# Kernel optimization log

Hardware: AMD Instinct MI355X
Metric: run time of the kernel (lower is better)

The kernel has to match this reference:

```python
"""One inference step (4 trunk layers) of a hybrid decoder: parallel short gated
convolution branch and RG-LRU branch merged by per-channel sigmoid gates, with a
dense SwiGLU channel mixer and sandwich RMSNorm around every sub-layer.

Inputs:
  x_prompt      (BATCH, SEQ, D_MODEL)          new prompt sequences, positions 0..SEQ-1
  x_sample      (DEC_BATCH, DEC_SEQ, D_MODEL)  new tokens, positions PAST_LEN..PAST_LEN+DEC_SEQ-1
  state_conv_a  (DEPTH, DEC_BATCH, CONV_A_W-1, D_A)  last 2 rows of the gated conv input C*(W_in x)
  state_conv_b  (DEPTH, DEC_BATCH, CONV_B_W-1, D_B)  last 3 rows of the RG-LRU conv input
  state_lru_h   (DEPTH, DEC_BATCH, D_B)              RG-LRU hidden state
  + weights (stacked over DEPTH)
Returns tuple:
  (y_prompt (BATCH, SEQ, D_MODEL),
   y_sample (DEC_BATCH, DEC_SEQ, D_MODEL),
   new_conv_a_prompt (DEPTH, BATCH, CONV_A_W-1, D_A),
   new_conv_b_prompt (DEPTH, BATCH, CONV_B_W-1, D_B),
   new_lru_h_prompt  (DEPTH, BATCH, D_B),
   new_conv_a_sample (DEPTH, DEC_BATCH, CONV_A_W-1, D_A),
   new_conv_b_sample (DEPTH, DEC_BATCH, CONV_B_W-1, D_B),
   new_lru_h_sample  (DEPTH, DEC_BATCH, D_B))
"""
import jax, jax.numpy as jnp
from jax import lax

D_MODEL = 2048
BATCH = 4
SEQ = 2048
DEPTH = 4
DEC_BATCH = 128
DEC_SEQ = 4

D_A = D_MODEL // 2
D_B = D_MODEL
CONV_A_W = 3
CONV_B_W = 4
N_BLOCKS = 16
BLOCK = D_B // N_BLOCKS
C_LRU = 8.0
FFN_HIDDEN = -(-8 * D_MODEL // (3 * 256)) * 256
EPS = 1e-6
IN_COLS = 3 * D_A + 2 * D_B + 2 * D_MODEL
SPLITS = [D_A, 2 * D_A, 3 * D_A, 3 * D_A + D_B, 3 * D_A + 2 * D_B, 3 * D_A + 2 * D_B + D_MODEL]


def rms_norm(x, g):
    xf = x.astype(jnp.float32)
    var = jnp.mean(xf * xf, axis=-1, keepdims=True)
    return (xf * lax.rsqrt(var + EPS) * g.astype(jnp.float32)).astype(x.dtype)


def causal_dwconv(u, buf, w):
    """Causal depthwise conv. u (B,T,C), buf (B,W-1,C) past rows, w (W,C).
    Returns y (B,T,C) and the last W-1 input rows (B,W-1,C)."""
    width = w.shape[0]
    t = u.shape[1]
    full = jnp.concatenate([buf.astype(u.dtype), u], axis=1)
    y = full[:, 0:t] * w[0]
    for k in range(1, width):
        y = y + full[:, k:k + t] * w[k]
    return y, full[:, full.shape[1] - (width - 1):]


def block_diag(x, w, b):
    xb = x.reshape(x.shape[0], x.shape[1], N_BLOCKS, BLOCK)
    y = jnp.einsum('bthi,hij->bthj', xb, w)
    return y.reshape(x.shape) + b


def rg_lru(x, h0, w_r, b_r, w_i, b_i, lam):
    """h_t = a_t h_{t-1} + sqrt(1-a_t^2) (i_t x_t), a_t = sigmoid(lam)^(C r_t)."""
    r = jax.nn.sigmoid(block_diag(x, w_r, b_r).astype(jnp.float32))
    i = jax.nn.sigmoid(block_diag(x, w_i, b_i).astype(jnp.float32))
    log_a = C_LRU * r * jax.nn.log_sigmoid(lam.astype(jnp.float32))
    a = jnp.exp(log_a)
    mult = jnp.sqrt(-jnp.expm1(2.0 * log_a))
    b = mult * i * x.astype(jnp.float32)
    b = b.at[:, 0].add(a[:, 0] * h0.astype(jnp.float32))

    def combine(left, right):
        a1, b1 = left
        a2, b2 = right
        return a1 * a2, a2 * b1 + b2

    _, h = lax.associative_scan(combine, (a, b), axis=1)
    return h.astype(x.dtype), h[:, -1].astype(h0.dtype)


def hybrid_layer(x, buf_a, buf_b, h0, w_in, conv_a_w, w_out_a, conv_b_w, conv_b_bias,
                 w_r, b_r, w_i, b_i, lam, w_out_b, w_o, g_pre_mix, g_post_mix,
                 g_pre_ffn, g_post_ffn, w_gate_up, w_down):
    u = rms_norm(x, g_pre_mix)
    proj = jnp.einsum('btd,dp->btp', u, w_in)
    a_bg, a_cg, a_x, b_x, b_gate, gate_a, gate_b = jnp.split(proj, SPLITS, axis=-1)
    conv_out, new_a = causal_dwconv(a_cg * a_x, buf_a, conv_a_w)
    y_a = jnp.einsum('btc,cd->btd', a_bg * conv_out, w_out_a)
    xb, new_b = causal_dwconv(b_x, buf_b, conv_b_w)
    xb = xb + conv_b_bias
    h_seq, h_last = rg_lru(xb, h0, w_r, b_r, w_i, b_i, lam)
    y_b = jnp.einsum('btc,cd->btd', h_seq * jax.nn.gelu(b_gate), w_out_b)
    merged = jax.nn.sigmoid(gate_a) * y_a + jax.nn.sigmoid(gate_b) * y_b
    mix = jnp.einsum('btd,de->bte', merged, w_o)
    x = x + rms_norm(mix, g_post_mix)
    v = rms_norm(x, g_pre_ffn)
    gu = jnp.einsum('btd,df->btf', v, w_gate_up)
    g, up = jnp.split(gu, 2, axis=-1)
    f = jnp.einsum('btf,fd->btd', jax.nn.silu(g) * up, w_down)
    x = x + rms_norm(f, g_post_ffn)
    return x, new_a, new_b, h_last


def setup_inputs(seed: int = 0) -> dict:
    key = jax.random.key(seed)
    ks = jax.random.split(key, 24)
    nrm = lambda k, shape, s: jax.random.normal(k, shape, jnp.float32) * s
    u = jax.random.uniform(ks[10], (DEPTH, D_B), jnp.float32, 0.9, 0.999)
    p = u ** (1.0 / C_LRU)
    lam = jnp.log(p) - jnp.log1p(-p)
    return {
        "x_prompt": nrm(ks[0], (BATCH, SEQ, D_MODEL), 1.0),
        "x_sample": nrm(ks[1], (DEC_BATCH, DEC_SEQ, D_MODEL), 1.0),
        "state_conv_a": nrm(ks[2], (DEPTH, DEC_BATCH, CONV_A_W - 1, D_A), 1.0),
        "state_conv_b": nrm(ks[3], (DEPTH, DEC_BATCH, CONV_B_W - 1, D_B), 1.0),
        "state_lru_h": nrm(ks[4], (DEPTH, DEC_BATCH, D_B), 0.5),
        "w_in": nrm(ks[5], (DEPTH, D_MODEL, IN_COLS), D_MODEL ** -0.5),
        "conv_a_w": nrm(ks[6], (DEPTH, CONV_A_W, D_A), CONV_A_W ** -0.5),
        "w_out_a": nrm(ks[7], (DEPTH, D_A, D_MODEL), D_A ** -0.5),
        "conv_b_w": nrm(ks[8], (DEPTH, CONV_B_W, D_B), CONV_B_W ** -0.5),
        "conv_b_bias": nrm(ks[9], (DEPTH, D_B), 0.02),
        "w_r": nrm(ks[11], (DEPTH, N_BLOCKS, BLOCK, BLOCK), BLOCK ** -0.5),
        "b_r": nrm(ks[12], (DEPTH, D_B), 0.02),
        "w_i": nrm(ks[13], (DEPTH, N_BLOCKS, BLOCK, BLOCK), BLOCK ** -0.5),
        "b_i": nrm(ks[14], (DEPTH, D_B), 0.02),
        "lru_lambda": lam,
        "w_out_b": nrm(ks[15], (DEPTH, D_B, D_MODEL), D_B ** -0.5),
        "w_o": nrm(ks[16], (DEPTH, D_MODEL, D_MODEL), D_MODEL ** -0.5),
        "norm_pre_mix": 1.0 + nrm(ks[17], (DEPTH, D_MODEL), 0.02),
        "norm_post_mix": 1.0 + nrm(ks[18], (DEPTH, D_MODEL), 0.02),
        "norm_pre_ffn": 1.0 + nrm(ks[19], (DEPTH, D_MODEL), 0.02),
        "norm_post_ffn": 1.0 + nrm(ks[20], (DEPTH, D_MODEL), 0.02),
        "w_gate_up": nrm(ks[21], (DEPTH, D_MODEL, 2 * FFN_HIDDEN), D_MODEL ** -0.5),
        "w_down": nrm(ks[22], (DEPTH, FFN_HIDDEN, D_MODEL), FFN_HIDDEN ** -0.5),
    }


def reference(x_prompt, x_sample, state_conv_a, state_conv_b, state_lru_h, w_in, conv_a_w,
              w_out_a, conv_b_w, conv_b_bias, w_r, b_r, w_i, b_i, lru_lambda, w_out_b, w_o,
              norm_pre_mix, norm_post_mix, norm_pre_ffn, norm_post_ffn, w_gate_up, w_down):
    bp = x_prompt.shape[0]
    dt = x_prompt.dtype
    zero_a = jnp.zeros((bp, CONV_A_W - 1, D_A), dt)
    zero_b = jnp.zeros((bp, CONV_B_W - 1, D_B), dt)
    zero_h = jnp.zeros((bp, D_B), state_lru_h.dtype)
    xp, xs = x_prompt, x_sample
    pa, pb, ph, sa, sb, sh = [], [], [], [], [], []
    for l in range(DEPTH):
        w = (w_in[l], conv_a_w[l], w_out_a[l], conv_b_w[l], conv_b_bias[l], w_r[l], b_r[l],
             w_i[l], b_i[l], lru_lambda[l], w_out_b[l], w_o[l], norm_pre_mix[l],
             norm_post_mix[l], norm_pre_ffn[l], norm_post_ffn[l], w_gate_up[l], w_down[l])
        xp, na, nb, nh = hybrid_layer(xp, zero_a, zero_b, zero_h, *w)
        pa.append(na); pb.append(nb); ph.append(nh)
        xs, na, nb, nh = hybrid_layer(xs, state_conv_a[l], state_conv_b[l], state_lru_h[l], *w)
        sa.append(na); sb.append(nb); sh.append(nh)
    return (xp, xs, jnp.stack(pa), jnp.stack(pb), jnp.stack(ph),
            jnp.stack(sa), jnp.stack(sb), jnp.stack(sh))
```

## Files before the change

### kernel.hip

```cpp
#include <hip/hip_runtime.h>
#include <cstdio>
#include <cstdint>

#ifndef MK_PER_PHASE
#define MK_PER_PHASE 0
#endif

constexpr int DM = 2048, DA = 1024, DB = 2048, FF = 5632, NL = 4;
constexpr int MPR = 8192, MSA = 512, M = MPR + MSA;
constexpr int TSEQ = 2048, NB = 4, NS = 128;
constexpr int NIN = 11264;
constexpr int PP = 10240;
constexpr int C_CX = 0, C_ABG = 1024, C_BX = 2048, C_BG = 4096, C_GA = 6144, C_GB = 8192;
constexpr int ZP = 3072;
constexpr float EPS = 1e-6f;
constexpr int NCH = 32, CHL = 64;

constexpr size_t MiB = 1u << 20;
constexpr size_t WS_CTL = 0, CTL_ZERO_BYTES = 64 * 1024;
constexpr size_t WL_IN = 0, WL_AB = 44 * MiB, WL_O = 56 * MiB, WL_GU = 64 * MiB, WL_DN = 108 * MiB, WL_RI = 130 * MiB, WL_STRIDE = 131 * MiB;
constexpr size_t WS_W = 1 * MiB;
constexpr size_t WS_U = WS_W + NL * WL_STRIDE;
constexpr size_t WS_V = WS_U + 34 * MiB;
constexpr size_t WS_PROJ = WS_V + 34 * MiB;
// ... 406 lines not shown
__device__ __forceinline__ unsigned xb_xcc_id() { return (unsigned)__builtin_amdgcn_s_getreg((3 << 11) | 20) & 0xFu; }
#define XB_SPIN(cond, bar) do { unsigned _sp = 0; while (cond) { __builtin_amdgcn_s_sleep(1); \
    if ((++_sp & 255u) == 0u) { if (xb_ld(&(bar)[XB_TMO])) break; if (_sp > XB_SPIN_CAP) { atomicAdd(&(bar)[XB_TMO], 1u); break; } } } } while (0)

struct XcdBarrier {
    unsigned* bar; unsigned x;
    volatile LAS unsigned* st;
};
__device__ __forceinline__ XcdBarrier xcd_barrier_post(unsigned* bar, volatile LAS unsigned* st) {
    XcdBarrier b; b.bar = bar; b.x = xb_xcc_id(); b.st = st;
    if (threadIdx.x == 0) (void)xb_add(&bar[XB_XCNT(b.x)], 1u);
    return b;
}
__device__ __forceinline__ void xcd_barrier_complete(unsigned* bar, unsigned x, unsigned& nloc, unsigned& nx) {
    const unsigned G = gridDim.x * gridDim.y * gridDim.z;
    unsigned sum, cnt, mine, sp = 0u;
    for (;;) {
        sum = 0u; cnt = 0u; mine = 0u;
#pragma unroll
        for (unsigned j = 0; j < 16; ++j) { const unsigned c = xb_ld(&bar[XB_XCNT(j)]); sum += c; cnt += (c > 0u) ? 1u : 0u; mine = (j == x) ? c : mine; }
        if (sum == G) break;
        __builtin_amdgcn_s_sleep(1);
        if ((++sp & 255u) == 0u) { if (xb_ld(&bar[XB_TMO])) break; if (sp > XB_SPIN_CAP) { atomicAdd(&bar[XB_TMO], 1u); break; } }
    }
    nloc = mine > 0u ? mine : 1u; nx = cnt > 0u ? cnt : 1u;
}
__device__ __forceinline__ void xcd_barrier(const XcdBarrier& b) {
    asm volatile("s_waitcnt vmcnt(0)" ::: "memory");
    __syncthreads();
    if (threadIdx.x == 0) {
        unsigned* bar = b.bar;
        __builtin_amdgcn_s_waitcnt(0);
        unsigned nloc = b.st[0], nx = b.st[1];
        if (nloc == 0u) { xcd_barrier_complete(bar, b.x, nloc, nx); b.st[0] = nloc; b.st[1] = nx; }
        const unsigned old = xb_add(&bar[XB_XSUB(b.x)], 1u);
        const unsigned gen = old / nloc;
        if (old + 1u == (gen + 1u) * nloc) {
            __builtin_amdgcn_fence(__ATOMIC_RELEASE, "agent");
            asm volatile("s_waitcnt vmcnt(0)" ::: "memory");
            const unsigned og = xb_add(&bar[XB_TOP], 1u);
            const unsigned tg = og / nx;
            if (og + 1u == (tg + 1u) * nx) xb_add(&bar[XB_TOPGEN], 1u);
            else XB_SPIN(xb_ld(&bar[XB_TOPGEN]) == tg, bar);
            __builtin_amdgcn_fence(__ATOMIC_ACQUIRE, "agent");
            xb_add(&bar[XB_XGEN(b.x)], 1u);
            asm volatile("s_waitcnt vmcnt(0)" ::: "memory");
        } else {
            XB_SPIN(xb_ld(&bar[XB_XGEN(b.x)]) == gen, bar);
            __builtin_amdgcn_fence(__ATOMIC_ACQUIRE, "agent");
            asm volatile("s_waitcnt vmcnt(0)" ::: "memory");
        }
    }
    __syncthreads();
}

constexpr int CW_BAR = 4096;
constexpr int PPL = 10;
struct Args { const float* in[23]; float* out; unsigned char* ws; int ph_lo, ph_hi; };
typedef const Args __attribute__((address_space(4)))* KArgs;
__device__ __forceinline__ KArgs kargs() { KArgs p = (KArgs)__builtin_amdgcn_kernarg_segment_ptr(); asm volatile("" : "+s"(p)); return p; }
enum { I_XP = 0, I_XS, I_SCA, I_SCB, I_SH, I_WIN, I_CAW, I_WOA, I_CBW, I_CBB, I_WR, I_BR, I_WI, I_BI, I_LAM, I_WOB, I_WO, I_NPM, I_NQM, I_NPF, I_NQF, I_WGU, I_WDN };

__device__ __forceinline__ float wave_sum(float v) {
#pragma unroll
    for (int o = 1; o < 64; o <<= 1) v += __shfl_xor(v, o);
    return v;
}

struct TrDesc { const float* W; const float* gk; bf16* WT; int Np, k0, n0, ldk, drow, dk; };
__device__ __forceinline__ void tr_load(const TrDesc& d, f32x4 (&va)[8], f32x4 (&vb)[8], f32x2 (&gg)[8], int lane) {
    const int lc = lane & 15, lr = lane >> 4;
#pragma unroll
    for (int i = 0; i < 8; ++i) { const int kk = 2 * (lr + 4 * i); const float* p = d.W + (size_t)(d.k0 + kk) * d.Np + d.n0 + 4 * lc;
        va[i] = *(const GAS f32x4*)p; vb[i] = *(const GAS f32x4*)(p + d.Np); }
#pragma unroll
    for (int i = 0; i < 8; ++i) { gg[i] = (f32x2){1.f, 1.f}; if (d.gk) gg[i] = *(const GAS f32x2*)(d.gk + d.k0 + 2 * (lr + 4 * i)); }
}
__device__ __forceinline__ void tr_store(const TrDesc& d, f32x4 (&va)[8], f32x4 (&vb)[8], const f32x2 (&gg)[8], LAS unsigned* T, int lane) {
    const int lc = lane & 15, lr = lane >> 4;
#pragma unroll
    for (int i = 0; i < 8; ++i) { va[i] = va[i] * gg[i].x; vb[i] = vb[i] * gg[i].y; }
#pragma unroll
    for (int i = 0; i < 8; ++i) { LAS unsigned* t = T + (lr + 4 * i) * 66 + 4 * lc;
        v2u a; a.x = pk2(va[i][0], vb[i][0]); a.y = pk2(va[i][1], vb[i][1]); v2u b; b.x = pk2(va[i][2], vb[i][2]); b.y = pk2(va[i][3], vb[i][3]);
        *(LAS v2u*)t = a; *(LAS v2u*)(t + 2) = b; }
    LDS_WAIT(); asm volatile("" ::: "memory");
    const int c = lane & 7;
#pragma unroll
    for (int j = 0; j < 8; ++j) { const int nn = (lane >> 3) + 8 * j; const LAS unsigned* sp = T + (4 * c) * 66 + nn;
        v4u o; o.x = sp[0]; o.y = sp[66]; o.z = sp[132]; o.w = sp[198];
        *(GAS v4u*)(d.WT + (size_t)(d.drow + nn) * d.ldk + d.dk + d.k0 + 8 * c) = o; }
    LDS_WAIT(); asm volatile("" ::: "memory");
}
__device__ __forceinline__ int map_in(int n) {
    if (n < 1024) return 2048 + n;
    if (n < 2048) { const int q = n - 1024; return 256 * (q >> 7) + (q & 127); }
    if (n < 3072) { const int q = n - 2048; return 256 * (q >> 7) + 128 + (q & 127); }
    if (n < 7168) return n;
    if (n < 9216) { const int q = n - 7168; return 7168 + 256 * (q >> 7) + (q & 127); }
    { const int q = n - 9216; return 7168 + 256 * (q >> 7) + 128 + (q & 127); }
}
__device__ __forceinline__ int map_gu(int n) {
    if (n < FF) return 256 * (n >> 7) + (n & 127);
    const int q = n - FF; return 256 * (q >> 7) + 128 + (q & 127);
}
constexpr int IT_IN = (DM / 64) * (NIN / 64), IT_OA = (DA / 64) * (DM / 64), IT_OB = (DB / 64) * (DM / 64), IT_O = (DM / 64) * (DM / 64), IT_GU = IT_IN, IT_DN = (FF / 64) * (DM / 64), IT_R = 16 * 4;
constexpr int IT_LAYER = IT_IN + IT_OA + IT_OB + IT_O + IT_GU + IT_DN + 2 * IT_R;

__device__ __forceinline__ TrDesc conv_desc(KArgs args, unsigned char* ws, int it) {
    const int l = it / IT_LAYER; int r = it - l * IT_LAYER;
    unsigned char* wl = ws + WS_W + (size_t)l * WL_STRIDE;
    TrDesc d; d.gk = nullptr; d.dk = 0; int kb, nb;
    if (r < IT_IN) { kb = r / (NIN / 64); nb = r % (NIN / 64); d.W = args->in[I_WIN] + (size_t)l * DM * NIN; d.Np = NIN; d.WT = (bf16*)(wl + WL_IN); d.ldk = DM; d.drow = map_in(64 * nb); d.gk = args->in[I_NPM] + (size_t)l * DM; }
    else if ((r -= IT_IN) < IT_OA) { kb = r / (DM / 64); nb = r % (DM / 64); d.W = args->in[I_WOA] + (size_t)l * DA * DM; d.Np = DM; d.WT = (bf16*)(wl + WL_AB); d.ldk = ZP; d.drow = 64 * nb; }
    else if ((r -= IT_OA) < IT_OB) { kb = r / (DM / 64); nb = r % (DM / 64); d.W = args->in[I_WOB] + (size_t)l * DB * DM; d.Np = DM; d.WT = (bf16*)(wl + WL_AB); d.ldk = ZP; d.drow = 64 * nb; d.dk = DA; }
    else if ((r -= IT_OB) < IT_O) { kb = r / (DM / 64); nb = r % (DM / 64); d.W = args->in[I_WO] + (size_t)l * DM * DM; d.Np = DM; d.WT = (bf16*)(wl + WL_O); d.ldk = DM; d.drow = 64 * nb; }
    else if ((r -= IT_O) < IT_GU) { kb = r / (NIN / 64); nb = r % (NIN / 64); d.W = args->in[I_WGU] + (size_t)l * DM * NIN; d.Np = NIN; d.WT = (bf16*)(wl + WL_GU); d.ldk = DM; d.drow = map_gu(64 * nb); d.gk = args->in[I_NPF] + (size_t)l * DM; }
    else if ((r -= IT_GU) < IT_DN) { kb = r / (DM / 64); nb = r % (DM / 64); d.W = args->in[I_WDN] + (size_t)l * FF * DM; d.Np = DM; d.WT = (bf16*)(wl + WL_DN); d.ldk = FF; d.drow = 64 * nb; }
    else { r -= IT_DN; const int isI = r >= IT_R; if (isI) r -= IT_R; const int hh = r >> 2; kb = (r >> 1) & 1; nb = r & 1;
        d.W = args->in[isI ? I_WI : I_WR] + (size_t)(l * 16 + hh) * 128 * 128; d.Np = 128; d.WT = (bf16*)(wl + WL_RI); d.ldk = 128; d.drow = hh * 256 + (isI ? 128 : 0) + 64 * nb; }
    d.k0 = 64 * kb; d.n0 = 64 * nb;
    return d;
}

__device__ __forceinline__ void thin_row(const bf16* yrow, const float* xin, bf16* xb, float* outf, float* rs, const float* g1, int lane) {
    f32x4 x[8];
    if (yrow) {
        f32x4 y[8]; float s = 0.f;
#pragma unroll
        for (int j = 0; j < 8; ++j) { const v2u w = ((const GAS v2u*)yrow)[lane + 64 * j]; y[j] = (f32x4){pg8::bflo(w.x), pg8::bfhi(w.x), pg8::bflo(w.y), pg8::bfhi(w.y)}; }
#pragma unroll
        for (int j = 0; j < 8; ++j) { const v2u w = ((const GAS v2u*)xb)[lane + 64 * j]; x[j] = (f32x4){pg8::bflo(w.x), pg8::bfhi(w.x), pg8::bflo(w.y), pg8::bfhi(w.y)}; }
#pragma unroll
        for (int j = 0; j < 8; ++j) s += (y[j].x * y[j].x + y[j].y * y[j].y) + (y[j].z * y[j].z + y[j].w * y[j].w);
        const float r1 = 1.0f / sqrtf(wave_sum(s) * (1.0f / DM) + EPS);
#pragma unroll
        for (int j = 0; j < 8; ++j) { const f32x4 g = ((const GAS f32x4*)g1)[lane + 64 * j]; x[j] += y[j] * r1 * g; }
    } else {
#pragma unroll
        for (int j = 0; j < 8; ++j) x[j] = ((const GAS f32x4*)xin)[lane + 64 * j];
    }
    if (outf) {
#pragma unroll
        for (int j = 0; j < 8; ++j) ((GAS f32x4*)outf)[lane + 64 * j] = x[j];
    } else {
        float s = 0.f;
#pragma unroll
        for (int j = 0; j < 8; ++j) { s += (x[j].x * x[j].x + x[j].y * x[j].y) + (x[j].z * x[j].z + x[j].w * x[j].w);
            v2u w; w.x = pk2(x[j].x, x[j].y); w.y = pk2(x[j].z, x[j].w); ((GAS v2u*)xb)[lane + 64 * j] = w; }
        const float r2 = 1.0f / sqrtf(wave_sum(s) * (1.0f / DM) + EPS);
        if (lane == 0) *rs = r2;
    }
}
__device__ __forceinline__ void convert_items(KArgs args, unsigned char* ws, LAS unsigned* T, int lo, int hi, int gw, int NGW, int lane, int K1 = (1 << 20), int gwf = -1, int NGWf = 1) {
    f32x4 a0[8], b0[8], a1[8], b1[8]; f32x2 g0[8], g1[8]; TrDesc d0 = {}, d1 = {};
    auto item = [&](int k) { return k < K1 ? lo + gw + k * NGW : (gwf >= 0 ? lo + K1 * NGW + gwf + (k - K1) * NGWf : hi); };
    int k = 0, it = item(0);
    if (it < hi) { d0 = conv_desc(args, ws, it); tr_load(d0, a0, b0, g0, lane); }
    while (it < hi) {
        int nx = item(k + 1);
        if (nx < hi) { d1 = conv_desc(args, ws, nx); tr_load(d1, a1, b1, g1, lane); }
        tr_store(d0, a0, b0, g0, T, lane);
        it = nx; ++k; if (it >= hi) break;
        nx = item(k + 1);
        if (nx < hi) { d0 = conv_desc(args, ws, nx); tr_load(d0, a0, b0, g0, lane); }
        tr_store(d1, a1, b1, g1, T, lane);
        it = nx; ++k;
    }
}
struct ThinIn { v2u y[8], x[8]; };
__device__ __forceinline__ void thin_load(ThinIn& I, const bf16* yrow, const bf16* xb, int lane) {
#pragma unroll
    for (int j = 0; j < 8; ++j) I.y[j] = ((const GAS v2u*)yrow)[lane + 64 * j];
#pragma unroll
    for (int j = 0; j < 8; ++j) I.x[j] = ((const GAS v2u*)xb)[lane + 64 * j];
}
__device__ __forceinline__ void thin_fin(const ThinIn& I, const f32x4 (&g)[8], bf16* xb, float* outf, float* rs, int lane) {
    f32x4 x[8], y[8]; float s = 0.f;
#pragma unroll
    for (int j = 0; j < 8; ++j) { y[j] = (f32x4){pg8::bflo(I.y[j].x), pg8::bfhi(I.y[j].x), pg8::bflo(I.y[j].y), pg8::bfhi(I.y[j].y)};
        x[j] = (f32x4){pg8::bflo(I.x[j].x), pg8::bfhi(I.x[j].x), pg8::bflo(I.x[j].y), pg8::bfhi(I.x[j].y)}; }
#pragma unroll
    for (int j = 0; j < 8; ++j) s += (y[j].x * y[j].x + y[j].y * y[j].y) + (y[j].z * y[j].z + y[j].w * y[j].w);
    const float r1 = 1.0f / sqrtf(wave_sum(s) * (1.0f / DM) + EPS);
#pragma unroll
    for (int j = 0; j < 8; ++j) x[j] += y[j] * r1 * g[j];
    if (outf) {
#pragma unroll
        for (int j = 0; j < 8; ++j) ((GAS f32x4*)outf)[lane + 64 * j] = x[j];
    } else {
        float s2 = 0.f;
#pragma unroll
        for (int j = 0; j < 8; ++j) { s2 += (x[j].x * x[j].x + x[j].y * x[j].y) + (x[j].z * x[j].z + x[j].w * x[j].w);
            v2u w; w.x = pk2(x[j].x, x[j].y); w.y = pk2(x[j].z, x[j].w); ((GAS v2u*)xb)[lane + 64 * j] = w; }
        const float r2 = 1.0f / sqrtf(wave_sum(s2) * (1.0f / DM) + EPS);
        if (lane == 0) *rs = r2;
    }
}
__device__ __forceinline__ void thin_rows(const bf16* Y, bf16* XB, float* X, float* RS, const float* g1, int gw, int NGW, int lane) {
    f32x4 g[8];
#pragma unroll
    for (int j = 0; j < 8; ++j) g[j] = ((const GAS f32x4*)g1)[lane + 64 * j];
    ThinIn A = {}, B = {};
    int m = gw;
    if (m < MPR) thin_load(A, Y + (size_t)m * DM, XB + (size_t)m * DM, lane);
    while (m < MPR) {
        int n = m + NGW;
        if (n < MPR) thin_load(B, Y + (size_t)n * DM, XB + (size_t)n * DM, lane);
        thin_fin(A, g, XB + (size_t)m * DM, X ? X + (size_t)m * DM : nullptr, RS + m, lane);
        m = n; if (m >= MPR) break;
        n = m + NGW;
        if (n < MPR) thin_load(A, Y + (size_t)n * DM, XB + (size_t)n * DM, lane);
        thin_fin(B, g, XB + (size_t)m * DM, X ? X + (size_t)m * DM : nullptr, RS + m, lane);
        m = n;
    }
}
template <int NPARTS>
__device__ __forceinline__ void thin_row_parts(LAS unsigned char* lds, const bf16* yrow, size_t pstride, bf16* xb, float* outf, float* rs, const float* g1, int tid) {
    LAS float* red = (LAS float*)lds;
    const int wave = tid >> 6, col = 4 * tid;
    v2u pw[NPARTS];
#pragma unroll
    for (int k = 0; k < NPARTS; ++k) pw[k] = *(const GAS v2u*)(yrow + (size_t)k * pstride + col);
    const v2u xw = *(const GAS v2u*)(xb + col); const f32x4 gg1 = *(const GAS f32x4*)(g1 + col);
    const f32x4 xr = {pg8::bflo(xw.x), pg8::bfhi(xw.x), pg8::bflo(xw.y), pg8::bfhi(xw.y)};
    f32x4 y = {0.f, 0.f, 0.f, 0.f};
#pragma unroll
    for (int k = 0; k < NPARTS; ++k) y += (f32x4){pg8::bflo(pw[k].x), pg8::bfhi(pw[k].x), pg8::bflo(pw[k].y), pg8::bfhi(pw[k].y)};
    float s = wave_sum((y.x * y.x + y.y * y.y) + (y.z * y.z + y.w * y.w));
    if ((tid & 63) == 0) red[wave] = s;
    LDS_WAIT(); __syncthreads();
    float tot = 0.f;
#pragma unroll
    for (int w = 0; w < 8; ++w) tot += red[w];
    const float r1 = 1.0f / sqrtf(tot * (1.0f / DM) + EPS);
    const f32x4 x = xr + y * r1 * gg1;
    if (outf) { *(GAS f32x4*)(outf + col) = x; }
    else {
        v2u wv; wv.x = pk2(x.x, x.y); wv.y = pk2(x.z, x.w); *(GAS v2u*)(xb + col) = wv;
        float s2 = wave_sum((x.x * x.x + x.y * x.y) + (x.z * x.z + x.w * x.w));
        if ((tid & 63) == 0) red[8 + wave] = s2;
        LDS_WAIT(); __syncthreads();
        float tot2 = 0.f;
#pragma unroll
        for (int w = 0; w < 8; ++w) tot2 += red[8 + w];
        if (tid == 0) *rs = 1.0f / sqrtf(tot2 * (1.0f / DM) + EPS);
    }
    __syncthreads();
}

template <int NPARTS>
__device__ __forceinline__ void thin_row_parts2(LAS unsigned char* lds, const bf16* slabs, size_t pstride, bf16* XBs, float* outs, float* RSs, const float* g1, int j0, int j1, bool has1, int tid) {
    LAS float* red = (LAS float*)lds;
    const int wave = tid >> 6, col = 4 * tid;
    const int jj[2] = {j0, has1 ? j1 : j0};
    v2u pw[2][NPARTS], xw[2];
#pragma unroll
    for (int r = 0; r < 2; ++r) {
#pragma unroll
        for (int k = 0; k < NPARTS; ++k) pw[r][k] = *(const GAS v2u*)(slabs + (size_t)jj[r] * DM + (size_t)k * pstride + col);
        xw[r] = *(const GAS v2u*)(XBs + (size_t)jj[r] * DM + col); }
    const f32x4 gg1 = *(const GAS f32x4*)(g1 + col);
    f32x4 y[2], x[2];
#pragma unroll
    for (int r = 0; r < 2; ++r) { y[r] = (f32x4){0.f, 0.f, 0.f, 0.f};
#pragma unroll
        for (int k = 0; k < NPARTS; ++k) y[r] += (f32x4){pg8::bflo(pw[r][k].x), pg8::bfhi(pw[r][k].x), pg8::bflo(pw[r][k].y), pg8::bfhi(pw[r][k].y)};
        const float s = wave_sum((y[r].x * y[r].x + y[r].y * y[r].y) + (y[r].z * y[r].z + y[r].w * y[r].w));
        if ((tid & 63) == 0) red[16 * r + wave] = s; }
    LDS_WAIT(); __syncthreads();
#pragma unroll
    for (int r = 0; r < 2; ++r) { float tot = 0.f;
#pragma unroll
        for (int w = 0; w < 8; ++w) tot += red[16 * r + w];
        const float r1 = 1.0f / sqrtf(tot * (1.0f / DM) + EPS);
        const f32x4 xr = {pg8::bflo(xw[r].x), pg8::bfhi(xw[r].x), pg8::bflo(xw[r].y), pg8::bfhi(xw[r].y)};
        x[r] = xr + y[r] * r1 * gg1; }
    if (outs) {
        *(GAS f32x4*)(outs + (size_t)j0 * DM + col) = x[0];
        if (has1) *(GAS f32x4*)(outs + (size_t)j1 * DM + col) = x[1];
    } else {
#pragma unroll
        for (int r = 0; r < 2; ++r) { if (r == 0 || has1) { v2u wv; wv.x = pk2(x[r].x, x[r].y); wv.y = pk2(x[r].z, x[r].w); *(GAS v2u*)(XBs + (size_t)jj[r] * DM + col) = wv; }
            const float s2 = wave_sum((x[r].x * x[r].x + x[r].y * x[r].y) + (x[r].z * x[r].z + x[r].w * x[r].w));
            if ((tid & 63) == 0) red[16 * r + 8 + wave] = s2; }
        LDS_WAIT(); __syncthreads();
        if (tid < 2 && (tid == 0 || has1)) { float tot2 = 0.f;
#pragma unroll
            for (int w = 0; w < 8; ++w) tot2 += red[16 * tid + 8 + w];
            RSs[jj[tid]] = 1.0f / sqrtf(tot2 * (1.0f / DM) + EPS); }
    }
    __syncthreads();
}

__device__ __forceinline__ void conva_item(KArgs args, const bf16* PROJ, bf16* Z, int l, int item) {
    const int cg = item & 127, r0 = 4 * (item >> 7), ch0 = 8 * cg;
    const float* cw = args->in[I_CAW] + (size_t)l * 3 * DA + ch0;
    float w0[8], w1[8], w2[8];
#pragma unroll
    for (int q = 0; q < 2; ++q) { const f32x4 a = *(const GAS f32x4*)(cw + 4 * q), b = *(const GAS f32x4*)(cw + DA + 4 * q), c = *(const GAS f32x4*)(cw + 2 * DA + 4 * q);
#pragma unroll
        for (int j = 0; j < 4; ++j) { w0[4 * q + j] = a[j]; w1[4 * q + j] = b[j]; w2[4 * q + j] = c[j]; } }
    float* out = args->out;
    v4u cxw[4], gw[4];
#pragma unroll
    for (int i = 0; i < 4; ++i) { cxw[i] = *(const GAS v4u*)(PROJ + (size_t)(r0 + i) * PP + C_CX + ch0); gw[i] = *(const GAS v4u*)(PROJ + (size_t)(r0 + i) * PP + C_ABG + ch0); }
    float p2[8], p1[8];
    const bool prompt = r0 < MPR; const int t0 = r0 & (TSEQ - 1), s = (r0 - MPR) >> 2;
    if (prompt) {
        if (t0 == 0) {
#pragma unroll
            for (int j = 0; j < 8; ++j) { p2[j] = 0.f; p1[j] = 0.f; }
        } else {
            const v4u a = *(const GAS v4u*)(PROJ + (size_t)(r0 - 2) * PP + C_CX + ch0), c = *(const GAS v4u*)(PROJ + (size_t)(r0 - 1) * PP + C_CX + ch0);
#pragma unroll
            for (int q = 0; q < 4; ++q) { p2[2 * q] = pg8::bflo(a[q]); p2[2 * q + 1] = pg8::bfhi(a[q]); p1[2 * q] = pg8::bflo(c[q]); p1[2 * q + 1] = pg8::bfhi(c[q]); }
        }
    } else {
        const float* st = args->in[I_SCA] + ((size_t)(l * NS + s) * 2) * DA + ch0;
        const f32x4 a0 = *(const GAS f32x4*)st, a1 = *(const GAS f32x4*)(st + 4), b0 = *(const GAS f32x4*)(st + DA), b1 = *(const GAS f32x4*)(st + DA + 4);
#pragma unroll
        for (int j = 0; j < 4; ++j) { p2[j] = a0[j]; p2[4 + j] = a1[j]; p1[j] = b0[j]; p1[4 + j] = b1[j]; }
    }
#pragma unroll
    for (int i = 0; i < 4; ++i) { const size_t r = (size_t)(r0 + i);
        float cur[8], g[8], z[8];
#pragma unroll
        for (int q = 0; q < 4; ++q) { cur[2 * q] = pg8::bflo(cxw[i][q]); cur[2 * q + 1] = pg8::bfhi(cxw[i][q]); g[2 * q] = pg8::bflo(gw[i][q]); g[2 * q + 1] = pg8::bfhi(gw[i][q]); }
#pragma unroll
        for (int j = 0; j < 8; ++j) { z[j] = g[j] * (w0[j] * p2[j] + w1[j] * p1[j] + w2[j] * cur[j]); p2[j] = p1[j]; p1[j] = cur[j]; }
        v4u o; o.x = pk2(z[0], z[1]); o.y = pk2(z[2], z[3]); o.z = pk2(z[4], z[5]); o.w = pk2(z[6], z[7]);
        *(GAS v4u*)(Z + r * ZP + ch0) = o;
        float* o2 = nullptr;
        if (prompt) { const int t = t0 + i; if (t >= TSEQ - 2) o2 = out + O_CAP + ((size_t)(l * NB + (r0 >> 11)) * 2 + (t - (TSEQ - 2))) * DA + ch0; }
        else if (i >= 2) o2 = out + O_CAS + ((size_t)(l * NS + s) * 2 + (i - 2)) * DA + ch0;
        if (o2) { *(GAS f32x4*)o2 = (f32x4){cur[0], cur[1], cur[2], cur[3]}; *(GAS f32x4*)(o2 + 4) = (f32x4){cur[4], cur[5], cur[6], cur[7]}; }
    }
}

struct ScanRegs { v4u w[5]; f32x4 sa[3], sb[3]; };
template <int MODE>
__device__ __forceinline__ void scan_load(ScanRegs& R, KArgs args, const bf16* PROJ, int l, int bq, int c, int h, int tid) {
    const int cgp = tid & 15, rq = tid >> 4, hc0 = 128 * h;
    if (MODE == 1) {
        const int row0 = bq * TSEQ + CHL * c;
#pragma unroll
        for (int e = 0; e < 5; ++e) { const int rr = 2 * rq - 3 + e;
            R.w[e] = (v4u){0u, 0u, 0u, 0u};
            if (c > 0 || rr >= 0) R.w[e] = *(const GAS v4u*)(PROJ + (size_t)(row0 + rr) * PP + C_BX + hc0 + 8 * cgp); }
    } else {
        const int sl = rq >> 1, tok0 = 2 * (rq & 1), row0 = MPR + 64 * bq + 4 * sl;
        const float* st = args->in[I_SCB] + ((size_t)(l * NS + 16 * bq + sl) * 3) * DB + hc0 + 8 * cgp;
#pragma unroll
        for (int e = 0; e < 5; ++e) { const int ti = tok0 - 3 + e;
            R.w[e] = (v4u){0u, 0u, 0u, 0u};
// ... 70 lines not shown
        for (int mt = 0; mt < 4; ++mt)
#pragma unroll
            for (int kk = 0; kk < 4; ++kk) { const bf16x8 a = *(const LAS bf16x8*)(XH + (16 * mt + fr) * XHP + 32 * kk + 8 * fq);
                ar[mt] = __builtin_amdgcn_mfma_f32_16x16x32_bf16(a, C.Br[kk], ar[mt], 0, 0, 0); ai[mt] = __builtin_amdgcn_mfma_f32_16x16x32_bf16(a, C.Bi[kk], ai[mt], 0, 0, 0); }
        const int mch = 16 * wid + fr;
#pragma unroll
        for (int mt = 0; mt < 4; ++mt)
#pragma unroll
            for (int j = 0; j < 4; ++j) { const int r = 16 * mt + 4 * fq + j;
                const float rr = pg8::fsig(ar[mt][j] + C.br), ii = pg8::fsig(ai[mt][j] + C.bi);
                const float l2 = rr * C.lsl;
                const float a = __builtin_amdgcn_exp2f(l2);
                const float y = l2 * 1.3862943611198906f;
                float em = -y * (1.0f + y * (0.5f + y * (0.16666667f + y * (0.041666668f + y * (0.008333334f + y * 0.0013888889f)))));
                em = (y > -0.35f) ? em : (1.0f - a * a);
                const float mult = __builtin_amdgcn_sqrtf(fmaxf(em, 0.f));
                av[mt][j] = a; bv[mt][j] = mult * ii * XF[r * 128 + mch]; }
    }
    LAS bf16* HT = (LAS bf16*)(lds + SC_HT);
    LAS bf16* CT = (LAS bf16*)(lds + SC_CT);
    const int mchn = 16 * wid + fr, gch = hc0 + mchn;
    if (MODE == 1) {
        float pa[4][4], pb[4][4], Ae[4], Be[4], At[4], Bt[4];
#pragma unroll
        for (int mt = 0; mt < 4; ++mt) { float A = 1.f, B = 0.f;
#pragma unroll
            for (int j = 0; j < 4; ++j) { B = av[mt][j] * B + bv[mt][j]; A *= av[mt][j]; pa[mt][j] = A; pb[mt][j] = B; }
            float Au = __shfl_up(A, 16), Bu = __shfl_up(B, 16); if (fq >= 1) { B = A * Bu + B; A = A * Au; }
            Au = __shfl_up(A, 32); Bu = __shfl_up(B, 32); if (fq >= 2) { B = A * Bu + B; A = A * Au; }
            Ae[mt] = __shfl_up(A, 16); Be[mt] = __shfl_up(B, 16); if (fq == 0) { Ae[mt] = 1.f; Be[mt] = 0.f; }
            At[mt] = __shfl(A, fr + 48); Bt[mt] = __shfl(B, fr + 48); }
        float Hc = 0.f, Ac = 1.f;
#pragma unroll
        for (int mt = 0; mt < 4; ++mt) { const float Hin = Ae[mt] * Hc + Be[mt], Ain = Ae[mt] * Ac;
#pragma unroll
            for (int j = 0; j < 4; ++j) { const int r = 16 * mt + 4 * fq + j;
                HT[r * XHP + mchn] = (bf16)f2bf(pa[mt][j] * Hin + pb[mt][j]); CT[r * XHP + mchn] = (bf16)f2bf(pa[mt][j] * Ain); }
            Hc = At[mt] * Hc + Bt[mt]; Ac = At[mt] * Ac; }
        if (fq == 0) SUM[((size_t)bq * NCH + c) * DB + gch] = (f32x2){Ac, Hc};
    } else {
#pragma unroll
        for (int mt = 0; mt < 4; ++mt) { const int s = 16 * bq + 4 * mt + fq;
            float H = args->in[I_SH][(size_t)(l * NS + s) * DB + gch];
#pragma unroll
            for (int j = 0; j < 4; ++j) { const int r = 16 * mt + 4 * fq + j; H = av[mt][j] * H + bv[mt][j]; HT[r * XHP + mchn] = (bf16)f2bf(H); }
            out[O_HS + (size_t)(l * NS + s) * DB + gch] = H; }
    }
    LDS_WAIT(); __syncthreads();
#pragma unroll
    for (int it = 0; it < 2; ++it) { const int q = tid + it * (NWAVES * 64), r = q >> 4, cc = q & 15; const size_t grow = (size_t)(row0 + r);
        const v4u hw = *(const LAS v4u*)(HT + r * XHP + 8 * cc);
        if (MODE == 1) {
            *(GAS v4u*)(HL + grow * DM + hc0 + 8 * cc) = hw;
            *(GAS v4u*)(CA + grow * DM + hc0 + 8 * cc) = *(const LAS v4u*)(CT + r * XHP + 8 * cc);
        } else {
            const v4u g = *(const GAS v4u*)(PROJ + grow * PP + C_BG + hc0 + 8 * cc);
            v4u o; o.x = pk2(pg8::bflo(hw.x) * pg8::bflo(g.x), pg8::bfhi(hw.x) * pg8::bfhi(g.x)); o.y = pk2(pg8::bflo(hw.y) * pg8::bflo(g.y), pg8::bfhi(hw.y) * pg8::bfhi(g.y));
            o.z = pk2(pg8::bflo(hw.z) * pg8::bflo(g.z), pg8::bfhi(hw.z) * pg8::bfhi(g.z)); o.w = pk2(pg8::bflo(hw.w) * pg8::bflo(g.w), pg8::bfhi(hw.w) * pg8::bfhi(g.w));
            *(GAS v4u*)(Z + grow * ZP + DA + hc0 + 8 * cc) = o;
        } }
}
__device__ __forceinline__ void fix_unit(KArgs args, LAS unsigned char* lds, const bf16* PROJ, bf16* Z, const bf16* HL, const bf16* CA, const f32x2* SUM, int l, int b, int c, int qd, int tid) {
    LAS float* HIN = (LAS float*)lds;
    const int ch0 = 512 * qd;
    const int row0 = b * TSEQ + CHL * c;
    v4u hw[8], cw[8], gw[8];
#pragma unroll
    for (int it = 0; it < 8; ++it) { const int q = tid + it * (NWAVES * 64), r = q >> 6, cc = q & 63; const size_t grow = (size_t)(row0 + r); const int col = ch0 + 8 * cc;
        hw[it] = *(const GAS v4u*)(HL + grow * DM + col); cw[it] = *(const GAS v4u*)(CA + grow * DM + col); gw[it] = *(const GAS v4u*)(PROJ + grow * PP + C_BG + col); }
    {
        float H = 0.f;
#pragma unroll
        for (int q0 = 0; q0 < 32; q0 += 8) { f32x2 sg[8];
#pragma unroll
            for (int q = 0; q < 8; ++q) { sg[q] = (f32x2){1.f, 0.f}; if (q0 + q < c) sg[q] = SUM[((size_t)b * NCH + q0 + q) * DB + ch0 + tid]; }
#pragma unroll
            for (int q = 0; q < 8; ++q) H = sg[q].x * H + sg[q].y; }
        HIN[tid] = H;
    }
    LDS_WAIT(); __syncthreads();
#pragma unroll
    for (int it = 0; it < 8; ++it) { const int q = tid + it * (NWAVES * 64), r = q >> 6, cc = q & 63; const size_t grow = (size_t)(row0 + r); const int col = ch0 + 8 * cc;
        const f32x4 i0 = *(const LAS f32x4*)(HIN + 8 * cc), i1 = *(const LAS f32x4*)(HIN + 8 * cc + 4);
        float hh[8];
        hh[0] = pg8::bflo(hw[it].x) + pg8::bflo(cw[it].x) * i0.x; hh[1] = pg8::bfhi(hw[it].x) + pg8::bfhi(cw[it].x) * i0.y; hh[2] = pg8::bflo(hw[it].y) + pg8::bflo(cw[it].y) * i0.z; hh[3] = pg8::bfhi(hw[it].y) + pg8::bfhi(cw[it].y) * i0.w;
        hh[4] = pg8::bflo(hw[it].z) + pg8::bflo(cw[it].z) * i1.x; hh[5] = pg8::bfhi(hw[it].z) + pg8::bfhi(cw[it].z) * i1.y; hh[6] = pg8::bflo(hw[it].w) + pg8::bflo(cw[it].w) * i1.z; hh[7] = pg8::bfhi(hw[it].w) + pg8::bfhi(cw[it].w) * i1.w;
        v4u o; o.x = pk2(hh[0] * pg8::bflo(gw[it].x), hh[1] * pg8::bfhi(gw[it].x)); o.y = pk2(hh[2] * pg8::bflo(gw[it].y), hh[3] * pg8::bfhi(gw[it].y));
        o.z = pk2(hh[4] * pg8::bflo(gw[it].z), hh[5] * pg8::bfhi(gw[it].z)); o.w = pk2(hh[6] * pg8::bflo(gw[it].w), hh[7] * pg8::bfhi(gw[it].w));
        *(GAS v4u*)(Z + grow * ZP + DA + col) = o;
        if (c == NCH - 1 && r == CHL - 1) { float* o2 = args->out + O_HP + (size_t)(l * NB + b) * DB + col;
            *(GAS f32x4*)o2 = (f32x4){hh[0], hh[1], hh[2], hh[3]}; *(GAS f32x4*)(o2 + 4) = (f32x4){hh[4], hh[5], hh[6], hh[7]}; }
    }
    __syncthreads();
}

__global__ void __launch_bounds__(NWAVES * 64, 2) fwd(Args args_by_value) {
    extern __shared__ __attribute__((aligned(16))) unsigned char lds_raw[];
    LAS unsigned char* lds = (LAS unsigned char*)lds_raw;
    volatile LAS unsigned* MISC = (volatile LAS unsigned*)(lds + MISC_OFF);
    const int tid = threadIdx.x, lane = tid & 63, wave = __builtin_amdgcn_readfirstlane(tid >> 6);
    const int G = gridDim.x, bx = blockIdx.x;
    const int vcu = (G % 8 == 0) ? (bx % 8) * (G / 8) + bx / 8 : bx;
    int lo, hi; unsigned* barw;
    { KArgs args = kargs(); lo = args->ph_lo; hi = args->ph_hi; barw = (unsigned*)(args->ws + WS_CTL) + CW_BAR; }
    for (int u = tid; u < (LDS_BYTES - LDSCTL_OFF) / 4; u += NWAVES * 64) ((LAS unsigned*)(lds + LDSCTL_OFF))[u] = 0u;
    __syncthreads();
    XcdBarrier bar; bar.bar = barw; bar.x = 0; bar.st = nullptr;
    if (hi - lo > 1) bar = xcd_barrier_post(barw, MISC + 8);
#ifndef PHMASK
#define PHMASK 0x7ff
#endif
#define RUN(p) (lo <= (p) && (p) < hi)
#define EN(k) ((PHMASK >> (k)) & 1)
#ifndef DUPMASK
#define DUPMASK 0
#endif
#define REP(k) for (int rep_ = 0; rep_ < 1 + ((DUPMASK >> (k)) & 1); ++rep_)
#ifndef BARX
#define BARX 0
#endif
#define SEAM(p) do { if (RUN(p) && RUN((p) + 1)) { xcd_barrier(bar); for (int bx_ = 0; bx_ < BARX; ++bx_) xcd_barrier(bar); } } while (0)
#define PH_BEGIN() KArgs args = kargs(); unsigned char* ws = args->ws; \
    bf16* XB = (bf16*)(ws + WS_U); float* RS = (float*)(ws + WS_RS); bf16* PROJ = (bf16*)(ws + WS_PROJ); bf16* Z = (bf16*)(ws + WS_Z); \
    float* TMP = (float*)(ws + WS_TMP); bf16* MRG = (bf16*)(ws + WS_MRG); float* Y32 = (float*)(ws + WS_Y32); bf16* HM = (bf16*)(ws + WS_HM); \
    f32x2* SUM = (f32x2*)(ws + WS_SUM); float* PARTS = (float*)(ws + WS_PARTS); float* X = args->out + O_X; \
    (void)XB; (void)RS; (void)PROJ; (void)Z; (void)TMP; (void)MRG; (void)Y32; (void)HM; (void)SUM; (void)PARTS; (void)X
    const int NGW = G * NWAVES;

    if (EN(0) && RUN(0)) REP(0) {
        PH_BEGIN(); const int gw = vcu * NWAVES + wave;
        LAS unsigned* T = (LAS unsigned*)(lds + RING_OFF + wave * 8448);
        convert_items(args, ws, T, 0, IT_LAYER, gw, NGW, lane);
        for (int m = gw; m < M; m += NGW) {
            const float* xin = (m < MPR) ? args->in[I_XP] + (size_t)m * DM : args->in[I_XS] + (size_t)(m - MPR) * DM;
            thin_row(nullptr, xin, XB + (size_t)m * DM, nullptr, RS + m, nullptr, lane);
        }
    }
    SEAM(0);

    for (int l = 0; l < NL; ++l) {
        const int pb = 1 + PPL * l;
#define OPAQUE_TID() int tid_o = threadIdx.x; asm volatile("" : "+v"(tid_o)); const int lane_o = tid_o & 63, wave_o = __builtin_amdgcn_readfirstlane(tid_o >> 6), gw_o = vcu * NWAVES + wave_o
        if (EN(1) && RUN(pb + 0)) REP(1) {
            PH_BEGIN(); unsigned char* wl = ws + WS_W + (size_t)l * WL_STRIDE; (void)wl;
            pg8::Gemm g{XB, (const bf16*)(wl + WL_IN), DM}; pg8::OrderFull S; S.init(M, NIN, DM, G, bx);
            pg8::EpiG1 E{PROJ, (pg8::u32x4*)Y32, RS};
            pg8::gemm_phase<pg8::EpiG1, pg8::OrderFull, true, true>(lds + RING_OFF, g, S, E);
        }
        SEAM(pb + 0);
        if (EN(2) && RUN(pb + 1)) REP(2) {
            PH_BEGIN(); unsigned char* wl = ws + WS_W + (size_t)l * WL_STRIDE;
            bf16* HL = (bf16*)TMP; bf16* CA = HL + (size_t)M * DM;
            constexpr int NPU = NB * NCH * 16, NSU = (MSA / 64) * 16;
            const int CK1 = (G > NSU) ? 7 : (1 << 20);
            OPAQUE_TID(); (void)lane_o; (void)gw_o;
            if ((vcu & 1) && l + 1 < NL) { convert_items(args, ws, (LAS unsigned*)(lds + RING_OFF + wave_o * 8448), (l + 1) * IT_LAYER, (l + 2) * IT_LAYER, gw_o, NGW, lane_o, CK1, (vcu < G - NSU) ? gw_o : -1, (G - NSU) * NWAVES); __syncthreads(); }
            {
                ScanConst C = {}; ScanRegs R = {}; int hprev = -1;
                if (vcu < NPU) { const int h = vcu & 15, bc = vcu >> 4; scan_load<1>(R, args, PROJ, l, bc / NCH, bc % NCH, h, tid_o); }
                for (int u = vcu; u < NPU; u += G) { const int h = u & 15, bc = u >> 4, c = bc % NCH, b = bc / NCH;
                    if (h != hprev) { __syncthreads(); scan_const(C, args, lds, (const bf16*)(wl + WL_RI), l, h, tid_o); LDS_WAIT(); __syncthreads(); hprev = h; }
                    const int un = u + G; const bool hn = un < NPU; const int nbc = un >> 4;
                    scan_unit<1>(args, lds, R, C, PROJ, Z, HL, CA, SUM, l, b, c, h, hn ? nbc / NCH : -1, nbc % NCH, un & 15, tid_o); }
            }
            for (int v = G - 1 - vcu; v < NSU; v += G) { const int h = v & 15, grp = v >> 4;
                int tid_s = tid_o; asm volatile("" : "+v"(tid_s));
                ScanConst C = {}; ScanRegs R = {}; __syncthreads(); scan_const(C, args, lds, (const bf16*)(wl + WL_RI), l, h, tid_s); LDS_WAIT(); __syncthreads(); scan_load<2>(R, args, PROJ, l, grp, 0, h, tid_s);
                scan_unit<2>(args, lds, R, C, PROJ, Z, HL, CA, SUM, l, grp, 0, h, -1, 0, 0, tid_s); }
            { int tid_c = tid_o; asm volatile("" : "+v"(tid_c));
              for (int it = vcu * (NWAVES * 64) + tid_c; it < (M / 4) * 128; it += G * (NWAVES * 64)) conva_item(args, PROJ, Z, l, it); }
            if (!(vcu & 1) && l + 1 < NL) { int tid_v = tid_o; asm volatile("" : "+v"(tid_v)); __syncthreads();
                convert_items(args, ws, (LAS unsigned*)(lds + RING_OFF + __builtin_amdgcn_readfirstlane(tid_v >> 6) * 8448), (l + 1) * IT_LAYER, (l + 2) * IT_LAYER, vcu * NWAVES + __builtin_amdgcn_readfirstlane(tid_v >> 6), NGW, tid_v & 63, CK1, (vcu < G - NSU) ? vcu * NWAVES + __builtin_amdgcn_readfirstlane(tid_v >> 6) : -1, (G - NSU) * NWAVES); }
        }
        SEAM(pb + 1);
        if (EN(3) && RUN(pb + 2)) REP(3) {
            PH_BEGIN();
            const bf16* HL = (const bf16*)TMP; const bf16* CA = HL + (size_t)M * DM;
            OPAQUE_TID(); (void)lane_o; (void)gw_o;
            for (int u = vcu; u < NB * NCH * 4; u += G) { const int qd = u & 3, bc = u >> 2, c = bc % NCH, b = bc / NCH;
                fix_unit(args, lds, PROJ, Z, HL, CA, SUM, l, b, c, qd, tid_o); }
        }
        SEAM(pb + 2);
        if (EN(4) && RUN(pb + 3)) REP(4) {
            PH_BEGIN(); unsigned char* wl = ws + WS_W + (size_t)l * WL_STRIDE; (void)wl;
            pg8::Gemm g{Z, (const bf16*)(wl + WL_AB), ZP}; pg8::OrderG3 S; S.init(G, bx);
            pg8::EpiG3 E{(const pg8::u32x4*)Y32, MRG, (bf16*)PARTS};
            pg8::gemm_phase<pg8::EpiG3, pg8::OrderG3, true, true>(lds + RING_OFF, g, S, E);
        }
        SEAM(pb + 3);
        if (EN(5) && RUN(pb + 4)) REP(5) {
            PH_BEGIN(); unsigned char* wl = ws + WS_W + (size_t)l * WL_STRIDE; (void)wl;
            OPAQUE_TID();
            for (int it = gw_o; it < MSA * 4; it += NGW) { const int r = it >> 2, q = it & 3;
                const bf16* p = (const bf16*)PARTS + (size_t)r * DM + 512 * q + 8 * lane_o;
                v4u pw[12];
#pragma unroll
                for (int k = 0; k < 12; ++k) pw[k] = *(const GAS v4u*)(p + (size_t)k * MSA * DM);
                float a[8] = {0.f, 0.f, 0.f, 0.f, 0.f, 0.f, 0.f, 0.f};
#pragma unroll
                for (int k = 0; k < 12; ++k) { a[0] += pg8::bflo(pw[k].x); a[1] += pg8::bfhi(pw[k].x); a[2] += pg8::bflo(pw[k].y); a[3] += pg8::bfhi(pw[k].y); a[4] += pg8::bflo(pw[k].z); a[5] += pg8::bfhi(pw[k].z); a[6] += pg8::bflo(pw[k].w); a[7] += pg8::bfhi(pw[k].w); }
                v4u o; o.x = pk2(a[0], a[1]); o.y = pk2(a[2], a[3]); o.z = pk2(a[4], a[5]); o.w = pk2(a[6], a[7]);
                *(GAS v4u*)(MRG + (size_t)(MPR + r) * DM + 512 * q + 8 * lane_o) = o; }
        }
        SEAM(pb + 4);
        if (EN(6) && RUN(pb + 5)) REP(6) {
            PH_BEGIN(); unsigned char* wl = ws + WS_W + (size_t)l * WL_STRIDE; (void)wl;
            pg8::Gemm g{MRG, (const bf16*)(wl + WL_O), DM}; pg8::OrderTail S; S.init(DM, 8, 0, G, bx);
            pg8::EpiY E{(bf16*)Y32, (bf16*)PARTS};
            pg8::gemm_phase<pg8::EpiY, pg8::OrderTail, true, true>(lds + RING_OFF, g, S, E);
        }
        SEAM(pb + 5);
        if (EN(7) && RUN(pb + 6)) {
            PH_BEGIN();
            OPAQUE_TID();
            const float* g1 = args->in[I_NQM] + (size_t)l * DM;
            thin_rows((const bf16*)Y32, XB, nullptr, RS, g1, gw_o, NGW, lane_o);
            for (int j = vcu; j < MSA; j += 2 * G)
                thin_row_parts2<8>(lds, (const bf16*)PARTS, (size_t)MSA * DM, XB + (size_t)MPR * DM, nullptr, RS + MPR, g1, j, j + G, j + G < MSA, tid_o);
        }
        SEAM(pb + 6);
        if (EN(8) && RUN(pb + 7)) REP(8) {
            PH_BEGIN(); unsigned char* wl = ws + WS_W + (size_t)l * WL_STRIDE; (void)wl;
            pg8::Gemm g{XB, (const bf16*)(wl + WL_GU), DM}; pg8::OrderFull S; S.init(M, NIN, DM, G, bx);
            pg8::EpiG5 E{HM, RS};
            pg8::gemm_phase<pg8::EpiG5, pg8::OrderFull, true, true>(lds + RING_OFF, g, S, E);
        }
        SEAM(pb + 7);
        if (EN(9) && RUN(pb + 8)) REP(9) {
            PH_BEGIN(); unsigned char* wl = ws + WS_W + (size_t)l * WL_STRIDE; (void)wl;
            pg8::Gemm g{HM, (const bf16*)(wl + WL_DN), FF}; pg8::OrderTail S; S.init(FF, 16, 12, G, bx);
            pg8::EpiY E{(bf16*)Y32, (bf16*)PARTS};
            pg8::gemm_phase<pg8::EpiY, pg8::OrderTail, true, true>(lds + RING_OFF, g, S, E);
        }
        SEAM(pb + 8);
        if (EN(10) && RUN(pb + 9)) {
            PH_BEGIN();
            OPAQUE_TID();
            const bool lastl = (l == NL - 1);
            const float* g1 = args->in[I_NQF] + (size_t)l * DM;
            thin_rows((const bf16*)Y32, XB, lastl ? X : nullptr, RS, g1, gw_o, NGW, lane_o);
            for (int j = vcu; j < MSA; j += 2 * G)
                thin_row_parts2<16>(lds, (const bf16*)PARTS, (size_t)MSA * DM, XB + (size_t)MPR * DM, lastl ? X + (size_t)MPR * DM : nullptr, RS + MPR, g1, j, j + G, j + G < MSA, tid_o);
        }
        SEAM(pb + 9);
    }
#undef RUN
#undef SEAM
}

constexpr int NPHASES = 1 + PPL * NL;
extern "C" void kernel_launch(void* const* d_in, const int* in_sizes, int n_in, void* d_out, int out_size, void* d_ws, size_t ws_size, hipStream_t stream) {
    static int grid = 0;
    if (grid == 0) {
        if (n_in != 23 || ws_size < WS_END) { fprintf(stderr, "kernel_launch: unexpected shapes: n_in %d out %d ws %zu (need %zu)\n", n_in, out_size, ws_size, (size_t)WS_END); grid = -1; return; }
        int dev = 0, cus = 0, per_cu = 0;
        if (hipGetDevice(&dev) != hipSuccess || hipDeviceGetAttribute(&cus, hipDeviceAttributeMultiprocessorCount, dev) != hipSuccess) { grid = -1; return; }
        if (hipFuncSetAttribute((const void*)fwd, hipFuncAttributeMaxDynamicSharedMemorySize, LDS_BYTES) != hipSuccess) { fprintf(stderr, "kernel_launch: hipFuncSetAttribute failed\n"); grid = -1; return; }
        if (hipOccupancyMaxActiveBlocksPerMultiprocessor(&per_cu, (const void*)fwd, NWAVES * 64, LDS_BYTES) != hipSuccess || per_cu < 1)
            fprintf(stderr, "kernel_launch: note: occupancy query reports %d workgroups per CU\n", per_cu);
        (void)hipGetLastError();
        grid = cus;
    }
    if (grid < 0) return;
    if (hipMemsetAsync((char*)d_ws + WS_CTL, 0, CTL_ZERO_BYTES, stream) != hipSuccess) { fprintf(stderr, "kernel_launch: memset failed\n"); return; }
    Args a{};
    for (int i = 0; i < 23; ++i) a.in[i] = (const float*)d_in[i];
    a.out = (float*)d_out; a.ws = (unsigned char*)d_ws;
#if MK_PER_PHASE
    for (int p = 0; p < NPHASES; ++p) { a.ph_lo = p; a.ph_hi = p + 1; hipLaunchKernelGGL(fwd, dim3(grid), dim3(NWAVES * 64), LDS_BYTES, stream, a); }
#else
    a.ph_lo = 0; a.ph_hi = NPHASES;
    hipLaunchKernelGGL(fwd, dim3(grid), dim3(NWAVES * 64), LDS_BYTES, stream, a);
#endif
    const hipError_t le = hipPeekAtLastError();
    if (le != hipSuccess) fprintf(stderr, "kernel_launch: launch failed: %s\n", hipGetErrorName(le));
}
```

Baseline: 5.017 ms.

## Simplify weight-convert item schedule and batch four-row loads in thin RMSNorm rows

Removes the two-segment item schedule in convert_items, which sent the tail of the next-layer weight conversion to CUs not busy with the sample scan, and returns to a plain strided schedule. Adds a fast path to thin_rows: when a wave owns exactly four rows, it issues all four row loads before finishing any of them, so more memory traffic is in flight. The first part undoes an earlier load-balancing tweak and may shift conversion work back onto busier CUs. The second part raises register pressure.

```diff
diff --git a/kernel.hip b/kernel.hip
--- a/kernel.hip
+++ b/kernel.hip
@@ -582,20 +582,19 @@
         if (lane == 0) *rs = r2;
     }
 }
-__device__ __forceinline__ void convert_items(KArgs args, unsigned char* ws, LAS unsigned* T, int lo, int hi, int gw, int NGW, int lane, int K1 = (1 << 20), int gwf = -1, int NGWf = 1) {
+__device__ __forceinline__ void convert_items(KArgs args, unsigned char* ws, LAS unsigned* T, int lo, int hi, int gw, int NGW, int lane) {
     f32x4 a0[8], b0[8], a1[8], b1[8]; f32x2 g0[8], g1[8]; TrDesc d0 = {}, d1 = {};
-    auto item = [&](int k) { return k < K1 ? lo + gw + k * NGW : (gwf >= 0 ? lo + K1 * NGW + gwf + (k - K1) * NGWf : hi); };
-    int k = 0, it = item(0);
+    int it = lo + gw;
     if (it < hi) { d0 = conv_desc(args, ws, it); tr_load(d0, a0, b0, g0, lane); }
     while (it < hi) {
-        int nx = item(k + 1);
+        int nx = it + NGW;
         if (nx < hi) { d1 = conv_desc(args, ws, nx); tr_load(d1, a1, b1, g1, lane); }
         tr_store(d0, a0, b0, g0, T, lane);
-        it = nx; ++k; if (it >= hi) break;
-        nx = item(k + 1);
+        it = nx; if (it >= hi) break;
+        nx = it + NGW;
         if (nx < hi) { d0 = conv_desc(args, ws, nx); tr_load(d0, a0, b0, g0, lane); }
         tr_store(d1, a1, b1, g1, T, lane);
-        it = nx; ++k;
+        it = nx;
     }
 }
 struct ThinIn { v2u y[8], x[8]; };
@@ -631,6 +630,18 @@
     f32x4 g[8];
 #pragma unroll
     for (int j = 0; j < 8; ++j) g[j] = ((const GAS f32x4*)g1)[lane + 64 * j];
+    if (gw + 3 * NGW < MPR && gw + 4 * NGW >= MPR) {
+        ThinIn I0, I1, I2, I3;
+        thin_load(I0, Y + (size_t)gw * DM, XB + (size_t)gw * DM, lane);
+        thin_load(I1, Y + (size_t)(gw + NGW) * DM, XB + (size_t)(gw + NGW) * DM, lane);
+        thin_load(I2, Y + (size_t)(gw + 2 * NGW) * DM, XB + (size_t)(gw + 2 * NGW) * DM, lane);
+        thin_load(I3, Y + (size_t)(gw + 3 * NGW) * DM, XB + (size_t)(gw + 3 * NGW) * DM, lane);
+        thin_fin(I0, g, XB + (size_t)gw * DM, X ? X + (size_t)gw * DM : nullptr, RS + gw, lane);
+        thin_fin(I1, g, XB + (size_t)(gw + NGW) * DM, X ? X + (size_t)(gw + NGW) * DM : nullptr, RS + gw + NGW, lane);
+        thin_fin(I2, g, XB + (size_t)(gw + 2 * NGW) * DM, X ? X + (size_t)(gw + 2 * NGW) * DM : nullptr, RS + gw + 2 * NGW, lane);
+        thin_fin(I3, g, XB + (size_t)(gw + 3 * NGW) * DM, X ? X + (size_t)(gw + 3 * NGW) * DM : nullptr, RS + gw + 3 * NGW, lane);
+        return;
+    }
     ThinIn A = {}, B = {};
     int m = gw;
     if (m < MPR) thin_load(A, Y + (size_t)m * DM, XB + (size_t)m * DM, lane);
@@ -1007,9 +1018,8 @@
             PH_BEGIN(); unsigned char* wl = ws + WS_W + (size_t)l * WL_STRIDE;
             bf16* HL = (bf16*)TMP; bf16* CA = HL + (size_t)M * DM;
             constexpr int NPU = NB * NCH * 16, NSU = (MSA / 64) * 16;
-            const int CK1 = (G > NSU) ? 7 : (1 << 20);
             OPAQUE_TID(); (void)lane_o; (void)gw_o;
-            if ((vcu & 1) && l + 1 < NL) { convert_items(args, ws, (LAS unsigned*)(lds + RING_OFF + wave_o * 8448), (l + 1) * IT_LAYER, (l + 2) * IT_LAYER, gw_o, NGW, lane_o, CK1, (vcu < G - NSU) ? gw_o : -1, (G - NSU) * NWAVES); __syncthreads(); }
+            if ((vcu & 1) && l + 1 < NL) { convert_items(args, ws, (LAS unsigned*)(lds + RING_OFF + wave_o * 8448), (l + 1) * IT_LAYER, (l + 2) * IT_LAYER, gw_o, NGW, lane_o); __syncthreads(); }
             {
                 ScanConst C = {}; ScanRegs R = {}; int hprev = -1;
                 if (vcu < NPU) { const int h = vcu & 15, bc = vcu >> 4; scan_load<1>(R, args, PROJ, l, bc / NCH, bc % NCH, h, tid_o); }
@@ -1025,7 +1035,7 @@
             { int tid_c = tid_o; asm volatile("" : "+v"(tid_c));
               for (int it = vcu * (NWAVES * 64) + tid_c; it < (M / 4) * 128; it += G * (NWAVES * 64)) conva_item(args, PROJ, Z, l, it); }
             if (!(vcu & 1) && l + 1 < NL) { int tid_v = tid_o; asm volatile("" : "+v"(tid_v)); __syncthreads();
-                convert_items(args, ws, (LAS unsigned*)(lds + RING_OFF + __builtin_amdgcn_readfirstlane(tid_v >> 6) * 8448), (l + 1) * IT_LAYER, (l + 2) * IT_LAYER, vcu * NWAVES + __builtin_amdgcn_readfirstlane(tid_v >> 6), NGW, tid_v & 63, CK1, (vcu < G - NSU) ? vcu * NWAVES + __builtin_amdgcn_readfirstlane(tid_v >> 6) : -1, (G - NSU) * NWAVES); }
+                convert_items(args, ws, (LAS unsigned*)(lds + RING_OFF + __builtin_amdgcn_readfirstlane(tid_v >> 6) * 8448), (l + 1) * IT_LAYER, (l + 2) * IT_LAYER, vcu * NWAVES + __builtin_amdgcn_readfirstlane(tid_v >> 6), NGW, tid_v & 63); }
         }
         SEAM(pb + 1);
         if (EN(3) && RUN(pb + 2)) REP(3) {
```

Measured after the change: 4.995 ms (median of 2 runs). Within noise of the previous version (-0.4%).
